# Kernel optimization log

Measured on AMD Instinct MI355X. Metric: run time of the kernel, lower is better.

## Reference

```python
import math
import jax, jax.numpy as jnp
from jax import lax

D_MODEL = 1024
BATCH = 16
SEQ = 2048
DEPTH = 2

CTX_LEN = 256
GRID_W = 64
Q_BLOCK = 128
ROPE_THETA = 10000.0
EPS = 1e-6
HEAD_DIM = 64
N_BRANCH = 4
BRANCH_WIDTH = 4 * HEAD_DIM
MLA_HEADS = 4
MLA_Q_LORA = 192
MLA_KV_LORA = 128
MLA_NOPE = 64
MLA_ROPE = 32
MLA_V = 64
MLA_QK = MLA_NOPE + MLA_ROPE
NA_HEADS = 4
NA_ROWS = 8
NA_COLS = 16
DIFF_HEADS = 4
DIFF_DIM = 32
GQA_HEADS = 4
GQA_KV_HEADS = 2
D_FF = 4 * D_MODEL
SPLIT_SIZES = (MLA_Q_LORA, MLA_KV_LORA, MLA_ROPE,
               3 * NA_HEADS * HEAD_DIM,
               3 * DIFF_HEADS * 2 * DIFF_DIM,
               (GQA_HEADS + 2 * GQA_KV_HEADS) * HEAD_DIM,
               N_BRANCH * D_MODEL)
IN_COLS = sum(SPLIT_SIZES)


def rmsnorm(x, g):
    xf = x.astype(jnp.float32)
    y = xf * lax.rsqrt(jnp.mean(xf * xf, axis=-1, keepdims=True) + EPS)
    return (y * g.astype(jnp.float32)).astype(x.dtype)


def modulate(h, shift, scale):
    return h * (1.0 + scale) + shift


def split_last(z, sizes):
    parts, start = [], 0
    for n in sizes:
        parts.append(z[..., start:start + n])
        start += n
    return parts


def flat_heads(o):
    return o.reshape(*o.shape[:2], -1)


def rope_tables(rows, cols, rot_dim):
    n = rot_dim // 4
    inv_freq = jnp.power(ROPE_THETA, -jnp.arange(n, dtype=jnp.float32) / n)
    ang_r = rows.astype(jnp.float32)[:, None] * inv_freq
    ang_c = cols.astype(jnp.float32)[:, None] * inv_freq
    ang = jnp.concatenate([ang_r, ang_r, ang_c, ang_c], axis=-1)
    return jnp.cos(ang), jnp.sin(ang)


def apply_rope(t, cos, sin):
    shape = (cos.shape[0],) + (1,) * (t.ndim - 3) + (cos.shape[-1],)
    cos, sin = cos.reshape(shape), sin.reshape(shape)
    t1, t2, t3, t4 = jnp.split(t, 4, axis=-1)
    rot = jnp.concatenate([-t2, t1, -t4, t3], axis=-1)
    return (t * cos + rot * sin).astype(t.dtype)


def sweep_query_blocks(fn, q):
    B, S = q.shape[:2]
    nb = S // Q_BLOCK
    qb = jnp.moveaxis(q.reshape(B, nb, Q_BLOCK, *q.shape[2:]), 1, 0)
    out = lax.map(fn, qb)
    return jnp.moveaxis(out, 0, 1).reshape(B, S, *out.shape[3:])


def gqa_attention(q, k, v):
    B, _, H, d = q.shape
    n_kv = k.shape[2]
    G = H // n_kv
    scale = d ** -0.5

    def block(qb):
        qb = qb.reshape(B, Q_BLOCK, n_kv, G, d)
        s = jnp.einsum('bqngd,bknd->bngqk', qb, k).astype(jnp.float32) * scale
        p = jax.nn.softmax(s, axis=-1).astype(v.dtype)
        o = jnp.einsum('bngqk,bknd->bqngd', p, v)
        return o.reshape(B, Q_BLOCK, H, v.shape[-1])

    return sweep_query_blocks(block, q)


def mla_mixer(zl, zc, rope, g_qa, w_uq, g_kva, w_ukv, g_q, g_k, need_ctx):
    cos, sin = rope

    def queries(cq):
        q = (rmsnorm(cq, g_qa) @ w_uq).reshape(*cq.shape[:2], MLA_HEADS, MLA_QK)
        return rmsnorm(q, g_q)

    def keys_values(ckv, k_rope):
        kv = (rmsnorm(ckv, g_kva) @ w_ukv).reshape(*ckv.shape[:2], MLA_HEADS, MLA_NOPE + MLA_V)
        k_rope = jnp.broadcast_to(k_rope[:, :, None, :], (*k_rope.shape[:2], MLA_HEADS, MLA_ROPE))
        k = jnp.concatenate([kv[..., :MLA_NOPE], k_rope], axis=-1)
        return rmsnorm(k, g_k), kv[..., MLA_NOPE:]

    def rotate(t):
        return jnp.concatenate([t[..., :MLA_NOPE], apply_rope(t[..., MLA_NOPE:], cos, sin)], axis=-1)

    cq, ckv, kr = zl
    cq_c, ckv_c, kr_c = zc
    ql = rotate(queries(cq))
    kl, vl = keys_values(ckv, kr)
    kl = rotate(kl)
    k_ctx, v_ctx = keys_values(ckv_c, kr_c)
    o = gqa_attention(ql, jnp.concatenate([kl, k_ctx], axis=1), jnp.concatenate([vl, v_ctx], axis=1))
    o_c = flat_heads(gqa_attention(queries(cq_c), k_ctx, v_ctx)) if need_ctx else None
    return flat_heads(o), o_c


def na_mixer(zl, zc, g_q, g_k, rpb, need_ctx):
    def qkv(z):
        z = z.reshape(*z.shape[:2], 3, NA_HEADS, HEAD_DIM)
        return rmsnorm(z[:, :, 0], g_q), rmsnorm(z[:, :, 1], g_k), z[:, :, 2]

    ql, kl, vl = qkv(zl)
    qc, k_ctx, v_ctx = qkv(zc)
    B, S = ql.shape[:2]
    n_rows = S // GRID_W
    win_r = min(NA_ROWS, n_rows)
    win_c = NA_COLS
    n_nb = win_r * win_c
    scale = HEAD_DIM ** -0.5

    def to_grid(t):
        return t.reshape(B, n_rows, GRID_W, NA_HEADS, HEAD_DIM)

    k_grid, v_grid = to_grid(kl), to_grid(vl)
    row_start = jnp.clip(jnp.arange(n_rows) - win_r // 2, 0, n_rows - win_r)
    col = jnp.arange(GRID_W)
    col_idx = jnp.clip(col - win_c // 2, 0, GRID_W - win_c)[:, None] + jnp.arange(win_c)
    dc = col_idx - col[:, None] + (NA_COLS - 1)

    def row_block(args):
        q_row, r = args
        r0 = row_start[r]
        k_nb = jnp.take(lax.dynamic_slice_in_dim(k_grid, r0, win_r, axis=1), col_idx, axis=2)
        v_nb = jnp.take(lax.dynamic_slice_in_dim(v_grid, r0, win_r, axis=1), col_idx, axis=2)
        dr = r0 + jnp.arange(win_r) - r + (NA_ROWS - 1)
        bias = rpb[:, dr[:, None, None], dc[None, :, :]].transpose(0, 2, 1, 3)
        s_nb = jnp.einsum('bqhd,brqchd->bhqrc', q_row, k_nb).astype(jnp.float32) * scale + bias.astype(jnp.float32)
        s_ctx = jnp.einsum('bqhd,bkhd->bhqk', q_row, k_ctx).astype(jnp.float32) * scale
        p = jax.nn.softmax(jnp.concatenate([s_nb.reshape(B, NA_HEADS, GRID_W, n_nb), s_ctx], axis=-1), axis=-1)
        p = p.astype(v_nb.dtype)
        p_nb = p[..., :n_nb].reshape(B, NA_HEADS, GRID_W, win_r, win_c)
        return (jnp.einsum('bhqrc,brqchd->bqhd', p_nb, v_nb)
                + jnp.einsum('bhqk,bkhd->bqhd', p[..., n_nb:], v_ctx))

    out = lax.map(row_block, (jnp.moveaxis(to_grid(ql), 1, 0), jnp.arange(n_rows)))
    o = jnp.moveaxis(out, 0, 1).reshape(B, S, NA_HEADS * HEAD_DIM)
    o_c = flat_heads(gqa_attention(qc, k_ctx, v_ctx)) if need_ctx else None
    return o, o_c


def diff_mixer(zl, zc, rope, g_q, g_k, lq1, lk1, lq2, lk2, g_sub, lam_init, need_ctx):
    cos, sin = rope
    width = DIFF_HEADS * 2 * DIFF_DIM

    def qk(z, which, g):
        t = z[..., which * width:(which + 1) * width].reshape(*z.shape[:2], DIFF_HEADS, 2, DIFF_DIM)
        return rmsnorm(t, g)

    def vals(z):
        return z[..., 2 * width:].reshape(*z.shape[:2], DIFF_HEADS, 2 * DIFF_DIM)

    lam = (jnp.exp(jnp.sum(lq1.astype(jnp.float32) * lk1.astype(jnp.float32)))
           - jnp.exp(jnp.sum(lq2.astype(jnp.float32) * lk2.astype(jnp.float32))) + lam_init)
    scale = DIFF_DIM ** -0.5

    def attend(q, k, v):
        def block(qb):
            s = jnp.einsum('bqhmd,bkhmd->bhmqk', qb, k).astype(jnp.float32) * scale
            p = jax.nn.softmax(s, axis=-1)
            p_diff = (p[:, :, 0] - lam * p[:, :, 1]).astype(v.dtype)
            return jnp.einsum('bhqk,bkhd->bqhd', p_diff, v)
        o = rmsnorm(sweep_query_blocks(block, q), g_sub) * (1.0 - lam_init)
        return flat_heads(o)

    ql = apply_rope(qk(zl, 0, g_q), cos, sin)
    kl = apply_rope(qk(zl, 1, g_k), cos, sin)
    vl = vals(zl)
    k_ctx, v_ctx = qk(zc, 1, g_k), vals(zc)
    o = attend(ql, jnp.concatenate([kl, k_ctx], axis=1), jnp.concatenate([vl, v_ctx], axis=1))
    o_c = attend(qk(zc, 0, g_q), k_ctx, v_ctx) if need_ctx else None
    return o, o_c


def gqa_mixer(zl, zc, rope, g_q, g_k, need_ctx):
    cos, sin = rope
    nq, nkv = GQA_HEADS * HEAD_DIM, GQA_KV_HEADS * HEAD_DIM

    def qkv(z):
        q = rmsnorm(z[..., :nq].reshape(*z.shape[:2], GQA_HEADS, HEAD_DIM), g_q)
        k = rmsnorm(z[..., nq:nq + nkv].reshape(*z.shape[:2], GQA_KV_HEADS, HEAD_DIM), g_k)
        v = z[..., nq + nkv:].reshape(*z.shape[:2], GQA_KV_HEADS, HEAD_DIM)
        return q, k, v

    ql, kl, vl = qkv(zl)
    qc, k_ctx, v_ctx = qkv(zc)
    ql, kl = apply_rope(ql, cos, sin), apply_rope(kl, cos, sin)
    o = gqa_attention(ql, jnp.concatenate([kl, k_ctx], axis=1), jnp.concatenate([vl, v_ctx], axis=1))
    o_c = flat_heads(gqa_attention(qc, k_ctx, v_ctx)) if need_ctx else None
    return flat_heads(o), o_c


def merge_branches(branches, z_gate, w_branch, w_out):
    o = jnp.stack(branches, axis=2)
    proj = jnp.einsum('bsnw,nwd->bsnd', o, w_branch)
    gate = jax.nn.sigmoid(z_gate.reshape(*z_gate.shape[:2], N_BRANCH, D_MODEL))
    return jnp.sum(gate * proj, axis=2) @ w_out


def sq_relu_mlp(h, w_up, w_down):
    return jnp.square(jax.nn.relu(h @ w_up)) @ w_down


def setup_inputs(seed: int = 0) -> dict:
    key = jax.random.key(seed)
    k = jax.random.split(key, 31)
    L, D = DEPTH, D_MODEL

    def nrm(i, shape, scale):
        return scale * jax.random.normal(k[i], shape, jnp.float32)

    def gain(i, shape):
        return 1.0 + nrm(i, shape, 0.1)

    return {
        'x': nrm(0, (BATCH, SEQ, D), 1.0),
        'c': nrm(1, (BATCH, D), 1.0),
        'ctx': nrm(2, (BATCH, CTX_LEN, D), 1.0),
        'c_ctx': nrm(3, (D,), 1.0),
        'w_ada': nrm(4, (L, D, 6 * D), 0.5 * D ** -0.5),
        'b_ada': nrm(5, (L, 6 * D), 0.02),
        'g_norm1': gain(6, (L, D)),
        'g_norm2': gain(7, (L, D)),
        'w_in': nrm(8, (L, D, IN_COLS), D ** -0.5),
        'g_mla_qa': gain(9, (L, MLA_Q_LORA)),
        'w_mla_uq': nrm(10, (L, MLA_Q_LORA, MLA_HEADS * MLA_QK), MLA_Q_LORA ** -0.5),
        'g_mla_kva': gain(11, (L, MLA_KV_LORA)),
        'w_mla_ukv': nrm(12, (L, MLA_KV_LORA, MLA_HEADS * (MLA_NOPE + MLA_V)), MLA_KV_LORA ** -0.5),
        'g_mla_q': gain(13, (L, MLA_QK)),
        'g_mla_k': gain(14, (L, MLA_QK)),
        'g_na_q': gain(15, (L, HEAD_DIM)),
        'g_na_k': gain(16, (L, HEAD_DIM)),
        'na_rpb': nrm(17, (L, NA_HEADS, 2 * NA_ROWS - 1, 2 * NA_COLS - 1), 0.02),
        'g_diff_q': gain(18, (L, DIFF_DIM)),
        'g_diff_k': gain(19, (L, DIFF_DIM)),
        'diff_lq1': nrm(20, (L, DIFF_DIM), 0.1),
        'diff_lk1': nrm(21, (L, DIFF_DIM), 0.1),
        'diff_lq2': nrm(22, (L, DIFF_DIM), 0.1),
        'diff_lk2': nrm(23, (L, DIFF_DIM), 0.1),
        'g_diff_sub': gain(24, (L, 2 * DIFF_DIM)),
        'g_gqa_q': gain(25, (L, HEAD_DIM)),
        'g_gqa_k': gain(26, (L, HEAD_DIM)),
        'w_branch': nrm(27, (L, N_BRANCH, BRANCH_WIDTH, D), BRANCH_WIDTH ** -0.5),
        'w_out': nrm(28, (L, D, D), D ** -0.5),
        'w_up': nrm(29, (L, D, D_FF), D ** -0.5),
# ... rest of the reference not shown
```

## Files before the change

### kernel.hip

```cpp
#include <hip/hip_runtime.h>
#include <hip/hip_cooperative_groups.h>
#include <cstdio>
namespace cg = cooperative_groups;

typedef _Float16 half_t;
typedef __attribute__((ext_vector_type(8))) _Float16 h8;
typedef __attribute__((ext_vector_type(4))) _Float16 h4;
typedef __attribute__((ext_vector_type(4))) float f4;
typedef __attribute__((ext_vector_type(16))) float f16v;

#define DI __device__ __forceinline__
#define LAS __attribute__((address_space(3)))

constexpr int NB = 16, SEQ = 2048, CTX = 256, TOK = 2304, NTOK = NB * TOK;
constexpr float LOG2E = 1.4426950408889634f;
constexpr float EPS = 1e-6f;

constexpr int NQK = 2048;
constexpr int NVT = 768;
constexpr int ZS = 576;
constexpr size_t W_QK = 0;
constexpr size_t W_V = W_QK + (size_t)NQK * 1024;
constexpr size_t W_GATE = W_V + (size_t)NVT * 1024;
constexpr size_t W_BR = W_GATE + (size_t)4096 * 1024;
constexpr size_t W_OUT = W_BR + (size_t)4 * 1024 * 256;
constexpr size_t W_UP = W_OUT + (size_t)1024 * 1024;
constexpr size_t W_DOWN = W_UP + (size_t)4096 * 1024;
constexpr size_t W_UQ = W_DOWN + (size_t)1024 * 4096;
constexpr size_t W_UK = W_UQ + (size_t)512 * 256;
constexpr size_t W_UV = W_UK + (size_t)256 * 256;
constexpr size_t W_LAYER = W_UV + (size_t)256 * 256;

constexpr size_t al256(size_t x) { return (x + 255) & ~(size_t)255; }
constexpr size_t OFF_BAR = 0;
constexpr size_t OFF_W = 16384;
constexpr size_t OFF_MOD = al256(OFF_W + 2 * W_LAYER * 2);
constexpr size_t OFF_XC = al256(OFF_MOD + (size_t)2 * 17 * 6144 * 4);
constexpr size_t OFF_H = al256(OFF_XC + (size_t)NB * CTX * 1024 * 4);
constexpr size_t OFF_BIG = al256(OFF_H + (size_t)NTOK * 1024 * 2);
constexpr size_t B_O = 0;
constexpr size_t B_QM = B_O + (size_t)NTOK * 1024;
constexpr size_t B_KM = B_QM + (size_t)NTOK * 384;
constexpr size_t B_VTM = B_KM + (size_t)NTOK * 384;
constexpr size_t B_QNA = B_VTM + (size_t)NTOK * 256;
constexpr size_t B_KNA = B_QNA + (size_t)NTOK * 256;
constexpr size_t B_VTNA = B_KNA + (size_t)NTOK * 256;
constexpr size_t B_QDF = B_VTNA + (size_t)NTOK * 256;
constexpr size_t B_KDF = B_QDF + (size_t)NTOK * 256;
constexpr size_t B_VTDF = B_KDF + (size_t)NTOK * 256;
constexpr size_t B_QG = B_VTDF + (size_t)NTOK * 256;
constexpr size_t B_KG = B_QG + (size_t)NTOK * 256;
constexpr size_t B_VTG = B_KG + (size_t)NTOK * 128;
constexpr size_t B_ZMLA = B_VTG + (size_t)NTOK * 128;
constexpr size_t B_END = B_ZMLA + (size_t)NTOK * ZS;
constexpr size_t B_M = B_O + (size_t)NTOK * 1024;
constexpr size_t GSLAB = (size_t)48 * 256 * 4096;
constexpr size_t B_G0 = B_M + (size_t)NTOK * 1024;
constexpr size_t B_G1 = B_G0 + GSLAB;
constexpr size_t B_P5END = B_G1 + GSLAB;
constexpr size_t B_U = 0;
constexpr size_t B_MAX = B_END > B_P5END ? B_END : B_P5END;
constexpr size_t WS_NEED = OFF_BIG + B_MAX * 2;
static_assert(B_MAX >= (size_t)NTOK * 4096, "u must fit");
static_assert(WS_NEED <= (size_t)536870912, "workspace budget");

constexpr int NTHR = 512, NWAVE = 8;
constexpr int GEMM_LDS = 131072;
constexpr int SMEM_BYTES = GEMM_LDS + 16;

struct Params {
  const float *x, *c, *ctx, *c_ctx, *w_ada, *b_ada, *g_norm1, *g_norm2, *w_in;
  const float *g_mla_qa, *w_mla_uq, *g_mla_kva, *w_mla_ukv, *g_mla_q, *g_mla_k;
  const float *g_na_q, *g_na_k, *na_rpb;
  const float *g_diff_q, *g_diff_k, *lq1, *lk1, *lq2, *lk2, *g_diff_sub;
  const float *g_gqa_q, *g_gqa_k, *w_branch, *w_out, *w_up, *w_down;
  float* out;
  char* ws;
};


typedef const Params __attribute__((address_space(4))) * KPtr;
DI KPtr kp() {
  KPtr q = (KPtr)__builtin_amdgcn_kernarg_segment_ptr();
  asm volatile("" : "+s"(q));
  return q;
}

DI int tid_opaque(int wv_) {
  unsigned z = 0u;
  asm volatile("" : "+v"(z));
  int t = (wv_ << 6) | (int)__builtin_amdgcn_mbcnt_hi(~0u, __builtin_amdgcn_mbcnt_lo(~0u, z));
  asm volatile("" : "+v"(t));
  return t;
}

DI float wave_sum(float v) {
#pragma unroll
  for (int o = 32; o > 0; o >>= 1) v += __shfl_xor(v, o);
  return v;
}

#define XB_TMO      128
#define XB_XCNT(j)  (256  + 64 * (j))
#define XB_XSUB(j)  (1280 + 64 * (j))
#define XB_XGEN(j)  (2304 + 64 * (j))
#define XB_TOP      3328
#define XB_TOPGEN   3392
#define XCD_BAR_WORDS 3456
#define XB_SPIN_CAP (1u << 22)
DI unsigned xb_ld(unsigned* p) { return __hip_atomic_load(p, __ATOMIC_RELAXED, __HIP_MEMORY_SCOPE_AGENT); }
DI unsigned xb_add(unsigned* p, unsigned v) { return __hip_atomic_fetch_add(p, v, __ATOMIC_RELAXED, __HIP_MEMORY_SCOPE_AGENT); }
DI unsigned xb_xcc_id() { return (unsigned)__builtin_amdgcn_s_getreg((3 << 11) | 20) & 0xFu; }
#define XB_SPIN(cond, bar) do { unsigned _sp = 0; while (cond) { __builtin_amdgcn_s_sleep(1); \
    if ((++_sp & 255u) == 0u) { if (xb_ld(&(bar)[XB_TMO])) break; if (_sp > XB_SPIN_CAP) { atomicAdd(&(bar)[XB_TMO], 1u); break; } } } } while (0)
DI void xcd_barrier_post(unsigned* bar, int wv_) {
  if (tid_opaque(wv_) == 0) (void)xb_add(&bar[XB_XCNT(xb_xcc_id())], 1u);
}
DI void xcd_barrier_complete(unsigned* bar, unsigned x, unsigned& nloc, unsigned& nx) {
  const unsigned G = gridDim.x * gridDim.y * gridDim.z;
  unsigned sum, cnt, mine, sp = 0u;
  for (;;) {
    sum = 0u; cnt = 0u; mine = 0u;
#pragma unroll
    for (unsigned j = 0; j < 16; ++j) { const unsigned c = xb_ld(&bar[XB_XCNT(j)]); sum += c; cnt += (c > 0u) ? 1u : 0u; mine = (j == x) ? c : mine; }
    if (sum == G) break;
    __builtin_amdgcn_s_sleep(1);
    if ((++sp & 255u) == 0u) { if (xb_ld(&bar[XB_TMO])) break; if (sp > XB_SPIN_CAP) { atomicAdd(&bar[XB_TMO], 1u); break; } }
  }
  nloc = mine > 0u ? mine : 1u; nx = cnt > 0u ? cnt : 1u;
}
DI void xcd_barrier(char* ws_, LAS unsigned char* lds_, int wv_) {
  asm volatile("s_waitcnt vmcnt(0)" ::: "memory");
  __syncthreads();
  if (tid_opaque(wv_) == 0) {
    char* wsl = ws_;
    asm volatile("" : "+s"(wsl));
    unsigned* bar = (unsigned*)(wsl + OFF_BAR);
    volatile LAS unsigned* st = (volatile LAS unsigned*)(lds_ + GEMM_LDS);
    const unsigned x = xb_xcc_id();
    __builtin_amdgcn_s_waitcnt(0);
    unsigned nloc = st[0], nx = st[1];
    if (nloc == 0u) { xcd_barrier_complete(bar, x, nloc, nx); st[0] = nloc; st[1] = nx; }
// ... 162 lines not shown
  GUnit cur, nxt;
  int ui = 0;
  if (!S.next(0, cur)) return;
  f4 acc[2][2][4][2];
#pragma unroll
  for (int a = 0; a < 2; ++a)
#pragma unroll
    for (int b = 0; b < 2; ++b)
#pragma unroll
      for (int m = 0; m < 4; ++m)
#pragma unroll
        for (int n = 0; n < 2; ++n) acc[a][b][m][n] = f4{0.f, 0.f, 0.f, 0.f};
  h8 At[4][2], B0[2][2], B1[2][2];
  const char* cA = cur.A;
  const char* cB = cur.B;
  G_STAGE(G_SB(0, 0), cB, cvB0, cvB1); G_STAGE(G_SA(0, 0), cA, cvA0, cvA1); G_STAGE(G_SB(0, 1), cB + chB, cvB0, cvB1); G_STAGE(G_SA(0, 1), cA + chA, cvA0, cvA1);
  if (wr == 1) G_BAR;
  G_WAIT_V(4); G_BAR;
  G_STAGE(G_SB(1, 0), cB + kstep, cvB0, cvB1); G_STAGE(G_SA(1, 0), cA + kstep, cvA0, cvA1); G_STAGE(G_SB(1, 1), cB + chB + kstep, cvB0, cvB1);
  G_WAIT_V(6); G_BAR;
  for (;;) {
    const bool has_next = S.next(ui + 1, nxt);
    const char* nA = has_next ? nxt.A : cA;
    const char* nB = has_next ? nxt.B : cB;
    int nt = cur.nt;
    asm volatile("" : "+s"(nt));
    for (int t = 0; t < nt; t += 2) {
      const bool last = (t == nt - 2);
      const char* a1 = cA + (size_t)(t + 1) * kstep;
      const char* a2 = last ? nA : cA + (size_t)(t + 2) * kstep;
      const char* b2 = last ? nB : cB + (size_t)(t + 2) * kstep;
      const char* a3 = a2 + kstep;
      const char* b3 = b2 + kstep;
      G_LDB(B0, 0, 0); G_SCHED; G_LDA(At, 0, 0); G_STAGE(G_SA(1, 1), a1 + chA, cvA0, cvA1);
      G_WAIT_L(8); G_BAR; G_WAIT_L(0); G_MMA(0, 0, At, B0); G_BAR; G_SCHED;
      G_LDB(B1, 0, 1); G_STAGE(G_SB(0, 0), b2, cvB0, cvB1);
      G_BAR; G_WAIT_L(0); G_MMA(0, 1, At, B1); G_BAR;
      G_LDA(At, 0, 1); G_STAGE(G_SA(0, 0), a2, cvA0, cvA1);
      G_BAR; G_WAIT_L(0); G_MMA(1, 0, At, B0); G_BAR; G_SCHED;
      G_STAGE(G_SB(0, 1), b2 + chB, cvB0, cvB1);
      G_WAIT_V(6); G_BAR; G_MMA(1, 1, At, B1); G_BAR;
      G_LDB(B0, 1, 0); G_SCHED; G_LDA(At, 1, 0); G_STAGE(G_SA(0, 1), a2 + chA, cvA0, cvA1);
      G_WAIT_L(8); G_BAR; G_WAIT_L(0); G_MMA(0, 0, At, B0); G_BAR; G_SCHED;
      G_LDB(B1, 1, 1); G_STAGE(G_SB(1, 0), b3, cvB0, cvB1);
      G_BAR; G_WAIT_L(0); G_MMA(0, 1, At, B1); G_BAR;
      G_LDA(At, 1, 1); G_STAGE(G_SA(1, 0), a3, cvA0, cvA1);
      G_BAR; G_WAIT_L(0); G_MMA(1, 0, At, B0); G_BAR; G_SCHED;
      G_STAGE(G_SB(1, 1), b3 + chB, cvB0, cvB1);
      G_WAIT_V(6); G_BAR; G_MMA(1, 1, At, B1); G_BAR;
    }
    E(acc, cur, wr, wc, fr, fq);
    if (!has_next) break;
#pragma unroll
    for (int a = 0; a < 2; ++a)
#pragma unroll
      for (int b = 0; b < 2; ++b)
#pragma unroll
        for (int m = 0; m < 4; ++m)
#pragma unroll
          for (int n = 0; n < 2; ++n) acc[a][b][m][n] = f4{0.f, 0.f, 0.f, 0.f};
    cur = nxt; cA = nA; cB = nB; ++ui;
  }
  G_WAIT_V(0);
  if (wr == 0) G_BAR;
  G_BAR;
#undef G_SA
#undef G_SB
#undef G_STAGE
#undef G_LDA
#undef G_LDB
#undef G_MMA
#undef G_WAIT_V
#undef G_WAIT_L
#undef G_BAR
#undef G_SCHED
}

DI h8 pack8(const f4& a, const f4& b) {
  h8 o;
  o[0] = (half_t)a[0]; o[1] = (half_t)a[1]; o[2] = (half_t)a[2]; o[3] = (half_t)a[3];
  o[4] = (half_t)b[0]; o[5] = (half_t)b[1]; o[6] = (half_t)b[2]; o[7] = (half_t)b[3];
  return o;
}
DI int row0_of(int pm, bool skip_ctx) { return skip_ctx ? (pm >> 3) * TOK + (pm & 7) * 256 : pm * 256; }

struct SchedInproj {
  const half_t* hbuf; const half_t* Wl; int G, c;
  static constexpr unsigned lda2 = 2048, ldb2 = 2048;
  DI bool next(int i, GUnit& u) const {
    const int L = i * G + c;
    u.nt = 16;
    if (L < 144 * 8) {
      tile_map(L, 144, 8, u.pm, u.pn);
      u.A = (const char*)(hbuf + (size_t)u.pm * 256 * 1024); u.B = (const char*)(Wl + W_QK + (size_t)u.pn * 256 * 1024); u.aux = 0;
      return true;
    }
    if (!tile_map(L - 144 * 8, 3, 144, u.pm, u.pn)) return false;
    u.A = (const char*)(Wl + W_V + (size_t)u.pm * 256 * 1024); u.B = (const char*)(hbuf + (size_t)u.pn * 256 * 1024); u.aux = 1;
    return true;
  }
};
struct EpiInproj {
  half_t* big;
  DI void operator()(const f4 (&acc)[2][2][4][2], const GUnit& u, int wr, int wc, int fr, int fq) const {
    if (u.aux == 0) {
      const int g0 = u.pm * 256, b = g0 / TOK, t0 = g0 - b * TOK + wr * 64;
#pragma unroll
      for (int bj = 0; bj < 2; ++bj) {
        const int cb = u.pn * 256 + bj * 128 + wc * 32;
        half_t* ptr; int ts;
        if (cb < 576) { ptr = big + B_ZMLA + (size_t)b * TOK * ZS + cb; ts = ZS; }
        else if (cb < 1088) { const int c = cb - 576, part = c >> 8, hh = (c >> 6) & 3; ptr = big + (part ? B_KNA : B_QNA) + (size_t)(b * 4 + hh) * TOK * 64 + (c & 63); ts = 64; }
        else if (cb < 1600) { const int c = cb - 1088, part = c >> 8, hm = (c >> 5) & 7; ptr = big + (part ? B_KDF : B_QDF) + (size_t)(b * 8 + hm) * TOK * 32; ts = 32; }
        else if (cb < 1856) { const int c = cb - 1600; ptr = big + B_QG + (size_t)(b * 4 + (c >> 6)) * TOK * 64 + (c & 63); ts = 64; }
        else if (cb < 1984) { const int c = cb - 1856; ptr = big + B_KG + (size_t)(b * 2 + (c >> 6)) * TOK * 64 + (c & 63); ts = 64; }
        else continue;
        const unsigned lo = (unsigned)(fr * ts + 8 * fq) * 2u;
        char* rb = (char*)(ptr + (size_t)t0 * ts);
#pragma unroll
        for (int ai = 0; ai < 2; ++ai)
#pragma unroll
          for (int m = 0; m < 4; ++m)
            *(h8*)(rb + (size_t)((ai * 128 + m * 16) * ts) * 2 + lo) = pack8(acc[ai][bj][m][0], acc[ai][bj][m][1]);
      }
    } else {
      const int g0 = u.pn * 256, b = g0 / TOK, t0 = g0 - b * TOK;
      const int nh = (u.pm == 2) ? 2 : 4;
      char* vt = (char*)(big + (u.pm == 0 ? B_VTNA : (u.pm == 1 ? B_VTDF : B_VTG)) + (size_t)b * nh * 64 * TOK + (size_t)(wr * 64) * TOK + t0 + wc * 32);
      const unsigned lo = (unsigned)(fr * TOK + 8 * fq) * 2u;
#pragma unroll
      for (int ai = 0; ai < 2; ++ai) {
        if (u.pm == 2 && ai == 1) continue;
#pragma unroll
        for (int m = 0; m < 4; ++m)
#pragma unroll
          for (int bj = 0; bj < 2; ++bj)
            *(h8*)(vt + ((size_t)(ai * 128 + m * 16) * TOK + bj * 128) * 2 + lo) = pack8(acc[ai][bj][m][0], acc[ai][bj][m][1]);
      }
    }
  }
};

struct SchedMlaQK {
  const half_t* Wl; const half_t* zmla; int G, c;
  static constexpr unsigned lda2 = ZS * 2, ldb2 = 512;
  DI bool next(int i, GUnit& u) const {
    const int L = i * G + c;
    u.nt = 4;
    if (L < 288) {
      tile_map(L, 144, 2, u.pm, u.pn);
      u.A = (const char*)(zmla + (size_t)u.pm * 256 * ZS);
      u.B = (const char*)(Wl + W_UQ + (size_t)u.pn * 256 * 256); u.aux = 0;
      return true;
    }
    if (L < 432) {
      u.pm = L - 288; u.pn = 0;
      u.A = (const char*)(zmla + 256 + (size_t)u.pm * 256 * ZS);
      u.B = (const char*)(Wl + W_UK); u.aux = 1;
      return true;
    }
    return false;
  }
};
struct SchedMlaV {
  const half_t* Wl; const half_t* zmla; int G, c;
  static constexpr unsigned lda2 = 512, ldb2 = ZS * 2;
  DI bool next(int i, GUnit& u) const {
// ... 342 lines not shown
      d2 += p->lq2[l * 32 + i] * p->lk2[l * 32 + i];
    }
    lam = expf(d1) - expf(d2) + lam_init;
    lam = __builtin_bit_cast(float, __builtin_amdgcn_readfirstlane(__builtin_bit_cast(int, lam)));
  }
  const float one_m_li = __builtin_bit_cast(float, __builtin_amdgcn_readfirstlane(__builtin_bit_cast(int, 1.f - lam_init)));
  const int per = 4 * 16 * NQB;
#pragma unroll
  for (int mixer = 0; mixer < 4; ++mixer) {
    const int lo = mixer * per;
    const int first = lo + (int)((blockIdx.x + gridDim.x - (lo % gridDim.x)) % gridDim.x);
    const int tid_m = tid_opaque(wv_);
    const int lane = tid_m & 63, h = lane >> 5;
#pragma unroll 1
    for (int item = first; item < lo + per; item += gridDim.x) {
      const int hi = item / (16 * NQB);
      const int rem = item - hi * 16 * NQB;
      const int b = rem / NQB, qb = rem - b * NQB;
      const bool qctx = qb == 4;
      const bool active = !qctx || wave < 4;
      const int q0 = active ? qb * 512 + wave * 64 : SEQ;
      const int hh = hi & 3;
      const int s0 = qctx ? SEQ : 0, n0t = qctx ? 4 : 36;
      f16v O[2][2];
      half_t* orow = obuf + (size_t)(b * TOK + q0) * 1024 + hh * 64;
      if (mixer == 0) {
        half_t* stash = (half_t*)(smem + ATT_STASH) + wave * 4096;
        attn_wg<32, false, 2>(big + B_QDF + (size_t)(b * 8 + hh * 2) * TOK * 32, big + B_KDF + (size_t)(b * 8 + hh * 2) * TOK * 32,
                              big + B_VTDF + (size_t)(b * 4 + hh) * 64 * TOK, q0, active, s0, n0t, 0, 0, nullptr, 0, smem, tid_m, O);
#pragma unroll
        for (int dvt = 0; dvt < 2; ++dvt)
#pragma unroll
          for (int qg = 0; qg < 2; ++qg)
#pragma unroll
            for (int i = 0; i < 16; ++i) stash[((dvt * 2 + qg) * 16 + i) * 64 + lane] = (half_t)O[dvt][qg][i];
        attn_wg<32, false, 2>(big + B_QDF + (size_t)(b * 8 + hh * 2 + 1) * TOK * 32, big + B_KDF + (size_t)(b * 8 + hh * 2 + 1) * TOK * 32,
                              big + B_VTDF + (size_t)(b * 4 + hh) * 64 * TOK, q0, active, s0, n0t, 0, 0, nullptr, 0, smem, tid_m, O);
#pragma unroll
        for (int qg = 0; qg < 2; ++qg) {
          float ss = 0.f;
#pragma unroll
          for (int dvt = 0; dvt < 2; ++dvt)
#pragma unroll
            for (int i = 0; i < 16; ++i) {
              const float v = (float)stash[((dvt * 2 + qg) * 16 + i) * 64 + lane] - lam * O[dvt][qg][i];
              O[dvt][qg][i] = v;
              ss += v * v;
            }
          ss += __shfl_xor(ss, 32);
          const float rstd = rsqrtf(ss * (1.f / 64.f) + EPS) * one_m_li;
#pragma unroll
          for (int dvt = 0; dvt < 2; ++dvt)
#pragma unroll
            for (int i = 0; i < 16; ++i) {
              const int dv = dvt * 32 + (i & 3) + 8 * (i >> 2) + 4 * h;
              O[dvt][qg][i] *= rstd * p->g_diff_sub[l * 64 + dv];
            }
        }
        if (active) store_o<2>(O, orow + 2 * 256, lane);
      } else if (mixer == 1) {
        attn_wg<96, false, 2>(big + B_QM + (size_t)(b * 4 + hh) * TOK * 96, big + B_KM + (size_t)(b * 4 + hh) * TOK * 96,
                              big + B_VTM + (size_t)(b * 4 + hh) * 64 * TOK, q0, active, s0, n0t, 0, 0, nullptr, 0, smem, tid_m, O);
        if (active) store_o<2>(O, orow + 0 * 256, lane);
      } else if (mixer == 2) {
        const int kv = hh >> 1;
        attn_wg<64, false, 2>(big + B_QG + (size_t)(b * 4 + hh) * TOK * 64, big + B_KG + (size_t)(b * 2 + kv) * TOK * 64,
                              big + B_VTG + (size_t)(b * 2 + kv) * 64 * TOK, q0, active, s0, n0t, 0, 0, nullptr, 0, smem, tid_m, O);
        if (active) store_o<2>(O, orow + 3 * 256, lane);
      } else {
        const int rq = q0 >> 6;
        const int rq0 = qb * 8;
        const int rlo = min(max(rq0 - 4, 0), 24), rhi = min(max(rq0 + 7 - 4, 0), 24) + 8;
        const int seg0s = rlo * 64, seg0n = qctx ? 0 : (rhi - rlo);
        attn_wg<64, true, 2>(big + B_QNA + (size_t)(b * 4 + hh) * TOK * 64, big + B_KNA + (size_t)(b * 4 + hh) * TOK * 64,
                             big + B_VTNA + (size_t)(b * 4 + hh) * 64 * TOK, q0, active, seg0s, seg0n, SEQ, 4,
                             p->na_rpb + (size_t)(l * 4 + hh) * 15 * 31, rq, smem, tid_m, O);
        if (active) store_o<2>(O, orow + 1 * 256, lane);
      }
    }
  }
}

struct SchedGate {
  const half_t* hbuf; const half_t* Wl; int pm0, cnt, G, c; bool skip_ctx;
  static constexpr unsigned lda2 = 2048, ldb2 = 2048;
  DI bool next(int i, GUnit& u) const {
    int pm, pn;
    if (!tile_map(i * G + c, cnt, 16, pm, pn)) return false;
    u.pm = pm0 + pm; u.pn = pn; u.nt = 16; u.aux = 0;
    u.A = (const char*)(hbuf + (size_t)row0_of(u.pm, skip_ctx) * 1024); u.B = (const char*)(Wl + W_GATE + (size_t)pn * 256 * 1024);
    return true;
  }
};
struct EpiGate {
  half_t* gb; int pm0;
  DI void operator()(const f4 (&acc)[2][2][4][2], const GUnit& u, int wr, int wc, int fr, int fq) const {
    char* rb = (char*)(gb + (size_t)((u.pm - pm0) * 256 + wr * 64) * 4096 + u.pn * 256 + wc * 32);
    const unsigned lo = (unsigned)(fr * 4096 + 8 * fq) * 2u;
#pragma unroll
    for (int ai = 0; ai < 2; ++ai)
#pragma unroll
      for (int m = 0; m < 4; ++m)
#pragma unroll
        for (int bj = 0; bj < 2; ++bj) {
          f4 a = acc[ai][bj][m][0], c = acc[ai][bj][m][1];
#pragma unroll
          for (int j = 0; j < 4; ++j) { a[j] = __builtin_amdgcn_rcpf(1.f + __expf(-a[j])); c[j] = __builtin_amdgcn_rcpf(1.f + __expf(-c[j])); }
          *(h8*)(rb + ((size_t)(ai * 128 + m * 16) * 4096 + bj * 128) * 2 + lo) = pack8(a, c);
        }
  }
};
struct SchedProj {
  const half_t* obuf; const half_t* Wl; int pm0, cnt, G, c; bool skip_ctx;
  static constexpr unsigned lda2 = 2048, ldb2 = 512;
  DI bool next(int i, GUnit& u) const {
    int pm, pn;
    if (!tile_map((i >> 2) * G + c, cnt, 4, pm, pn)) return false;
    const int br = i & 3;
    u.pm = pm0 + pm; u.pn = pn; u.nt = 4; u.aux = br;
    u.A = (const char*)(obuf + (size_t)row0_of(u.pm, skip_ctx) * 1024 + br * 256);
    u.B = (const char*)(Wl + W_BR + (size_t)(br * 1024 + pn * 256) * 256);
    return true;
  }
};
struct EpiProj {
  const half_t* gb; half_t* mbuf; int pm0; bool skip_ctx;
  DI void operator()(const f4 (&acc)[2][2][4][2], const GUnit& u, int wr, int wc, int fr, int fq) const {
    const int br = u.aux;
    const char* gp = (const char*)(gb + (size_t)((u.pm - pm0) * 256 + wr * 64) * 4096 + br * 1024 + u.pn * 256 + wc * 32);
    char* mp = (char*)(mbuf + (size_t)(row0_of(u.pm, skip_ctx) + wr * 64) * 1024 + u.pn * 256 + wc * 32);
    const unsigned glo = (unsigned)(fr * 4096 + 8 * fq) * 2u, mlo = (unsigned)(fr * 1024 + 8 * fq) * 2u;
#pragma unroll
    for (int ai = 0; ai < 2; ++ai)
#pragma unroll
      for (int m = 0; m < 4; ++m)
#pragma unroll
        for (int bj = 0; bj < 2; ++bj) {
          const h8 g = *(const h8*)(gp + ((size_t)(ai * 128 + m * 16) * 4096 + bj * 128) * 2 + glo);
          char* ma = mp + ((size_t)(ai * 128 + m * 16) * 1024 + bj * 128) * 2 + mlo;
          f4 a = acc[ai][bj][m][0], c = acc[ai][bj][m][1];
#pragma unroll
          for (int j = 0; j < 4; ++j) { a[j] *= (float)g[j]; c[j] *= (float)g[4 + j]; }
          if (br > 0) {
            const h8 pv = *(const h8*)ma;
#pragma unroll
            for (int j = 0; j < 4; ++j) { a[j] += (float)pv[j]; c[j] += (float)pv[4 + j]; }
          }
          *(h8*)ma = pack8(a, c);
        }
  }
};

__global__ void __launch_bounds__(NTHR) hybrid_block_megakernel(Params p) {
  __shared__ __attribute__((aligned(16))) char smem[SMEM_BYTES];
  char* ws = kp()->ws;
  if (ws == nullptr) cg::this_grid().sync();
  half_t* W = (half_t*)(ws + OFF_W);
  float* mods = (float*)(ws + OFF_MOD);
  float* xc = (float*)(ws + OFF_XC);
  half_t* hbuf = (half_t*)(ws + OFF_H);
  half_t* big = (half_t*)(ws + OFF_BIG);
  LAS unsigned char* lds = (LAS unsigned char*)smem;
  const int G = gridDim.x, cblk = blockIdx.x;

  const int wv_ = __builtin_amdgcn_readfirstlane((int)threadIdx.x >> 6);
  volatile LAS unsigned* st = (volatile LAS unsigned*)(lds + GEMM_LDS);
  if (threadIdx.x < 4) st[threadIdx.x] = 0u;
  __syncthreads();
  xcd_barrier_post((unsigned*)(ws + OFF_BAR), wv_);

  phase_mods(mods, smem, wv_);
  {
    int base = 0;
    float* tile = (float*)smem;
    for (int l = 0; l < 2; ++l) {
      half_t* Wl = W + (size_t)l * W_LAYER;
      const float* win = kp()->w_in + (size_t)l * 1024 * 6496;
      tconv_job(win, 6496, 0, 1024, 1024, 192, 256, Wl + W_QK, base, tile, wv_);
      tconv_job(win, 6496, 192, 1024, 1024, 128, 256, Wl + W_QK + (size_t)256 * 1024, base, tile, wv_);
      tconv_job(win, 6496, 320, 1024, 1024, 32, 64, Wl + W_QK + (size_t)512 * 1024, base, tile, wv_);
      tconv_job(win, 6496, 352, 1024, 1024, 256, 256, Wl + W_QK + (size_t)576 * 1024, base, tile, wv_);
      tconv_job(win, 6496, 608, 1024, 1024, 256, 256, Wl + W_QK + (size_t)832 * 1024, base, tile, wv_);
      tconv_job(win, 6496, 1120, 1024, 1024, 256, 256, Wl + W_QK + (size_t)1088 * 1024, base, tile, wv_);
      tconv_job(win, 6496, 1376, 1024, 1024, 256, 256, Wl + W_QK + (size_t)1344 * 1024, base, tile, wv_);
      tconv_job(win, 6496, 1888, 1024, 1024, 256, 256, Wl + W_QK + (size_t)1600 * 1024, base, tile, wv_);
      tconv_job(win, 6496, 2144, 1024, 1024, 128, 192, Wl + W_QK + (size_t)1856 * 1024, base, tile, wv_);
      tconv_job(win, 6496, 864, 1024, 1024, 256, 256, Wl + W_V, base, tile, wv_);
      tconv_job(win, 6496, 1632, 1024, 1024, 256, 256, Wl + W_V + (size_t)256 * 1024, base, tile, wv_);
      tconv_job(win, 6496, 2272, 1024, 1024, 128, 256, Wl + W_V + (size_t)512 * 1024, base, tile, wv_);
      tconv_job(win, 6496, 2400, 1024, 1024, 4096, 4096, Wl + W_GATE, base, tile, wv_);
      for (int br = 0; br < 4; ++br)
        tconv_job(kp()->w_branch + ((size_t)l * 4 + br) * 256 * 1024, 1024, 0, 256, 256, 1024, 1024, Wl + W_BR + (size_t)br * 1024 * 256, base, tile, wv_);
      tconv_job(kp()->w_out + (size_t)l * 1024 * 1024, 1024, 0, 1024, 1024, 1024, 1024, Wl + W_OUT, base, tile, wv_);
      tconv_job(kp()->w_up + (size_t)l * 1024 * 4096, 4096, 0, 1024, 1024, 4096, 4096, Wl + W_UP, base, tile, wv_);
      tconv_job(kp()->w_down + (size_t)l * 4096 * 1024, 1024, 0, 4096, 4096, 1024, 1024, Wl + W_DOWN, base, tile, wv_);
      tconv_job(kp()->w_mla_uq + (size_t)l * 192 * 384, 384, 0, 256, 192, 384, 512, Wl + W_UQ, base, tile, wv_);
      for (int hh = 0; hh < 4; ++hh) {
        tconv_job(kp()->w_mla_ukv + (size_t)l * 128 * 512, 512, hh * 128, 256, 128, 64, 64, Wl + W_UK + (size_t)hh * 64 * 256, base, tile, wv_);
        tconv_job(kp()->w_mla_ukv + (size_t)l * 128 * 512, 512, hh * 128 + 64, 256, 128, 64, 64, Wl + W_UV + (size_t)hh * 64 * 256, base, tile, wv_);
      }
    }
  }
  xcd_barrier(ws, lds, wv_);

  for (int l = 0; l < 2; ++l) {
    const bool need_ctx = (l == 0);
    const bool skip_ctx = !need_ctx;
    const half_t* Wl = W + (size_t)l * W_LAYER;
    const float* mods_l = mods + (size_t)l * 17 * 6144;
    const float* xl_src = (l == 0) ? kp()->x : kp()->out;
    const float* xc_src = (l == 0) ? kp()->ctx : xc;
    const int nrt = skip_ctx ? 128 : 144;

    phase_norm(xl_src, xc_src, kp()->g_norm1 + l * 1024, mods_l, 0, 1024, hbuf, false, wv_);
    xcd_barrier(ws, lds, wv_);
    {
      SchedInproj S{hbuf, Wl, G, cblk};
      EpiInproj E{big};
      gemm256<true>(lds, S, E, wv_);
    }
    xcd_barrier(ws, lds, wv_);
    {
      half_t* zmla = big + B_ZMLA;
      norm_rows<192, 32, 0, false>(zmla, ZS, NTOK, kp()->g_mla_qa + l * 192, 1.f, nullptr, wv_);
      norm_rows<128, 16, 0, false>(zmla + 256, ZS, NTOK, kp()->g_mla_kva + l * 128, 1.f, nullptr, wv_);
      norm_rows<64, 8, 0, false>(big + B_QNA, 64, NTOK * 4, kp()->g_na_q + l * 64, 0.125f * LOG2E, nullptr, wv_);
      norm_rows<64, 8, 0, false>(big + B_KNA, 64, NTOK * 4, kp()->g_na_k + l * 64, 1.f, nullptr, wv_);
      norm_rows<32, 4, 32, false>(big + B_QDF, 32, NTOK * 8, kp()->g_diff_q + l * 32, 0.17677669529663687f * LOG2E, nullptr, wv_);
      norm_rows<32, 4, 32, false>(big + B_KDF, 32, NTOK * 8, kp()->g_diff_k + l * 32, 1.f, nullptr, wv_);
      norm_rows<64, 8, 64, false>(big + B_QG, 64, NTOK * 4, kp()->g_gqa_q + l * 64, 0.125f * LOG2E, nullptr, wv_);
      norm_rows<64, 8, 64, false>(big + B_KG, 64, NTOK * 2, kp()->g_gqa_k + l * 64, 1.f, nullptr, wv_);
    }
    xcd_barrier(ws, lds, wv_);
    {
      SchedMlaQK S{Wl, big + B_ZMLA, G, cblk};
      EpiMla E{big};
      gemm256<true>(lds, S, E, wv_);
      SchedMlaV S2{Wl, big + B_ZMLA, G, cblk};
      gemm256<true>(lds, S2, E, wv_);
    }
    xcd_barrier(ws, lds, wv_);
    norm_rows<96, 16, 32, false>(big + B_QM, 96, NTOK * 4, kp()->g_mla_q + l * 96, 0.10206207261596575f * LOG2E, nullptr, wv_);
    norm_rows<96, 16, 32, true>(big + B_KM, 96, NTOK * 4, kp()->g_mla_k + l * 96, 1.f, big + B_ZMLA, wv_);
    xcd_barrier(ws, lds, wv_);
    phase_attn(l, big, need_ctx, smem, wv_);
    xcd_barrier(ws, lds, wv_);
    {
      const int nsplit = need_ctx ? 3 : 4, cnt = nrt / nsplit;
      for (int j = 0; j <= nsplit; ++j) {
        if (j < nsplit) {
          SchedGate S{hbuf, Wl, j * cnt, cnt, G, cblk, skip_ctx};
          EpiGate E{big + ((j & 1) ? B_G1 : B_G0), j * cnt};
          gemm256<true>(lds, S, E, wv_);
        }
        if (j > 0) {
          SchedProj S{big + B_O, Wl, (j - 1) * cnt, cnt, G, cblk, skip_ctx};
          EpiProj E{big + (((j - 1) & 1) ? B_G1 : B_G0), big + B_M, (j - 1) * cnt, skip_ctx};
          gemm256<true>(lds, S, E, wv_);
        }
        xcd_barrier(ws, lds, wv_);
      }
    }
    {
      SchedRows S{big + B_M, Wl + W_OUT, 1024, nrt, 4, G, cblk, skip_ctx, 2048u, 2048u};
      EpiResid E{xl_src, xc_src, kp()->out, xc, mods_l, 2048, skip_ctx};
      gemm256<false>(lds, S, E, wv_);
    }
    xcd_barrier(ws, lds, wv_);
    phase_norm(kp()->out, xc, kp()->g_norm2 + l * 1024, mods_l, 3072, 4096, hbuf, skip_ctx, wv_);
    xcd_barrier(ws, lds, wv_);
    {
      SchedRows S{hbuf, Wl + W_UP, 1024, nrt, 16, G, cblk, skip_ctx, 2048u, 2048u};
      EpiUp E{big + B_U, skip_ctx};
      gemm256<true>(lds, S, E, wv_);
    }
    xcd_barrier(ws, lds, wv_);
    {
      SchedRows S{big + B_U, Wl + W_DOWN, 4096, nrt, 4, G, cblk, skip_ctx, 8192u, 8192u};
      EpiResid E{kp()->out, xc, kp()->out, xc, mods_l, 5120, skip_ctx};
      gemm256<false>(lds, S, E, wv_);
    }
    if (l == 0) xcd_barrier(ws, lds, wv_);
  }
}

extern "C" void kernel_launch(void* const* d_in, const int* in_sizes, int n_in, void* d_out, int out_size, void* d_ws,
                              size_t ws_size, hipStream_t stream) {
  static int grid_blocks = 0;
  if (!grid_blocks) {
    int dev = 0, cus = 0, per_cu = 0;
    (void)hipGetDevice(&dev);
    (void)hipDeviceGetAttribute(&cus, hipDeviceAttributeMultiprocessorCount, dev);
    (void)hipOccupancyMaxActiveBlocksPerMultiprocessor(&per_cu, hybrid_block_megakernel, NTHR, 0);
    if (per_cu < 1) fprintf(stderr, "occupancy query returned %d\n", per_cu);
    grid_blocks = cus;
  }
  if (ws_size < WS_NEED) fprintf(stderr, "workspace too small: %zu < %zu\n", ws_size, (size_t)WS_NEED);
  (void)hipMemsetAsync((char*)d_ws + OFF_BAR, 0, XCD_BAR_WORDS * 4, stream);
  Params p{};
  const float** pf = (const float**)&p;
  for (int i = 0; i < 31; ++i) pf[i] = (const float*)d_in[i];
  p.out = (float*)d_out;
  p.ws = (char*)d_ws;
  void* args[] = {&p};
  hipError_t e = hipLaunchCooperativeKernel((void*)hybrid_block_megakernel, dim3(grid_blocks), dim3(NTHR), args, 0, stream);
  if (e != hipSuccess) fprintf(stderr, "cooperative launch failed: %s (grid %d)\n", hipGetErrorString(e), grid_blocks);
}
```

Measured before the change: 5.612 ms.

## Reorganize gate/branch-projection phase into latent and context chunks with single gate slab

Replaces the double-buffered, software-pipelined gate/projection loop (gate GEMM for chunk j overlapping projection for chunk j-1) with a sequential scheme. The latent tokens are handled in two chunks of 64 row tiles and the context tokens in an optional third chunk, each running the gate GEMM, a barrier, then the projection GEMM, all sharing one larger gate slab. A new row-mapping mode addresses the context-only rows. This gives fewer, larger phases and uses less workspace, but adds a grid barrier per chunk and drops the overlap between the gate and projection GEMMs.

```diff
diff --git a/kernel.hip b/kernel.hip
--- a/kernel.hip
+++ b/kernel.hip
@@ -54,10 +54,9 @@
 constexpr size_t B_ZMLA = B_VTG + (size_t)NTOK * 128;
 constexpr size_t B_END = B_ZMLA + (size_t)NTOK * ZS;
 constexpr size_t B_M = B_O + (size_t)NTOK * 1024;
-constexpr size_t GSLAB = (size_t)48 * 256 * 4096;
+constexpr size_t GSLAB = (size_t)64 * 256 * 4096;
 constexpr size_t B_G0 = B_M + (size_t)NTOK * 1024;
-constexpr size_t B_G1 = B_G0 + GSLAB;
-constexpr size_t B_P5END = B_G1 + GSLAB;
+constexpr size_t B_P5END = B_G0 + GSLAB;
 constexpr size_t B_U = 0;
 constexpr size_t B_MAX = B_END > B_P5END ? B_END : B_P5END;
 constexpr size_t WS_NEED = OFF_BIG + B_MAX * 2;
@@ -386,7 +385,7 @@
   o[4] = (half_t)b[0]; o[5] = (half_t)b[1]; o[6] = (half_t)b[2]; o[7] = (half_t)b[3];
   return o;
 }
-DI int row0_of(int pm, bool skip_ctx) { return skip_ctx ? (pm >> 3) * TOK + (pm & 7) * 256 : pm * 256; }
+DI int row0_of(int pm, int mode) { return mode == 0 ? pm * 256 : (mode == 1 ? (pm >> 3) * TOK + (pm & 7) * 256 : pm * TOK + SEQ); }
 
 struct SchedInproj {
   const half_t* hbuf; const half_t* Wl; int G, c;
@@ -895,13 +894,13 @@
 }
 
 struct SchedGate {
-  const half_t* hbuf; const half_t* Wl; int pm0, cnt, G, c; bool skip_ctx;
+  const half_t* hbuf; const half_t* Wl; int pm0, cnt, G, c, mode;
   static constexpr unsigned lda2 = 2048, ldb2 = 2048;
   DI bool next(int i, GUnit& u) const {
     int pm, pn;
     if (!tile_map(i * G + c, cnt, 16, pm, pn)) return false;
     u.pm = pm0 + pm; u.pn = pn; u.nt = 16; u.aux = 0;
-    u.A = (const char*)(hbuf + (size_t)row0_of(u.pm, skip_ctx) * 1024); u.B = (const char*)(Wl + W_GATE + (size_t)pn * 256 * 1024);
+    u.A = (const char*)(hbuf + (size_t)row0_of(u.pm, mode) * 1024); u.B = (const char*)(Wl + W_GATE + (size_t)pn * 256 * 1024);
     return true;
   }
 };
@@ -924,24 +923,24 @@
   }
 };
 struct SchedProj {
-  const half_t* obuf; const half_t* Wl; int pm0, cnt, G, c; bool skip_ctx;
+  const half_t* obuf; const half_t* Wl; int pm0, cnt, G, c, mode;
   static constexpr unsigned lda2 = 2048, ldb2 = 512;
   DI bool next(int i, GUnit& u) const {
     int pm, pn;
     if (!tile_map((i >> 2) * G + c, cnt, 4, pm, pn)) return false;
     const int br = i & 3;
     u.pm = pm0 + pm; u.pn = pn; u.nt = 4; u.aux = br;
-    u.A = (const char*)(obuf + (size_t)row0_of(u.pm, skip_ctx) * 1024 + br * 256);
+    u.A = (const char*)(obuf + (size_t)row0_of(u.pm, mode) * 1024 + br * 256);
     u.B = (const char*)(Wl + W_BR + (size_t)(br * 1024 + pn * 256) * 256);
     return true;
   }
 };
 struct EpiProj {
-  const half_t* gb; half_t* mbuf; int pm0; bool skip_ctx;
+  const half_t* gb; half_t* mbuf; int pm0, mode;
   DI void operator()(const f4 (&acc)[2][2][4][2], const GUnit& u, int wr, int wc, int fr, int fq) const {
     const int br = u.aux;
     const char* gp = (const char*)(gb + (size_t)((u.pm - pm0) * 256 + wr * 64) * 4096 + br * 1024 + u.pn * 256 + wc * 32);
-    char* mp = (char*)(mbuf + (size_t)(row0_of(u.pm, skip_ctx) + wr * 64) * 1024 + u.pn * 256 + wc * 32);
+    char* mp = (char*)(mbuf + (size_t)(row0_of(u.pm, mode) + wr * 64) * 1024 + u.pn * 256 + wc * 32);
     const unsigned glo = (unsigned)(fr * 4096 + 8 * fq) * 2u, mlo = (unsigned)(fr * 1024 + 8 * fq) * 2u;
 #pragma unroll
     for (int ai = 0; ai < 2; ++ai)
@@ -1059,16 +1058,18 @@
     phase_attn(l, big, need_ctx, smem, wv_);
     xcd_barrier(ws, lds, wv_);
     {
-      const int nsplit = need_ctx ? 3 : 4, cnt = nrt / nsplit;
-      for (int j = 0; j <= nsplit; ++j) {
-        if (j < nsplit) {
-          SchedGate S{hbuf, Wl, j * cnt, cnt, G, cblk, skip_ctx};
-          EpiGate E{big + ((j & 1) ? B_G1 : B_G0), j * cnt};
+      const int nsp = need_ctx ? 3 : 2;
+      for (int j = 0; j < nsp; ++j) {
+        const int mode = (j < 2) ? 1 : 2, pm0 = (j < 2) ? j * 64 : 0, cnt = (j < 2) ? 64 : 16;
+        {
+          SchedGate S{hbuf, Wl, pm0, cnt, G, cblk, mode};
+          EpiGate E{big + B_G0, pm0};
           gemm256<true>(lds, S, E, wv_);
         }
-        if (j > 0) {
-          SchedProj S{big + B_O, Wl, (j - 1) * cnt, cnt, G, cblk, skip_ctx};
-          EpiProj E{big + (((j - 1) & 1) ? B_G1 : B_G0), big + B_M, (j - 1) * cnt, skip_ctx};
+        xcd_barrier(ws, lds, wv_);
+        {
+          SchedProj S{big + B_O, Wl, pm0, cnt, G, cblk, mode};
+          EpiProj E{big + B_G0, big + B_M, pm0, mode};
           gemm256<true>(lds, S, E, wv_);
         }
         xcd_barrier(ws, lds, wv_);
```

Measured after the change: 5.307 ms. 5.4% less time.
